# Performance work log

Measured on AMD Instinct MI355X. Metric: run time of the kernel, lower is better.

Reference implementation:

```python
import numpy as np
import jax, jax.numpy as jnp
from jax import lax

D_MODEL = 1024
BATCH = 8
SEQ = 2048
DEPTH = 4

HEAD_DIM = 64
ROPE_THETA = 10000.0
RMS_EPS = 1e-6
A_HEADS = 8
A_KV = 1
A_WINDOW = 128
A_QBLOCK = 128
B_HEADS = 8
B_KV = 2
CMP_LEN = 32
CMP_STRIDE = 16
CMP_HIDDEN = 256
SLC_LEN = 64
SLC_TOPN = 8
WIN_LEN = 512
B_QBLOCK = 128
FORCE_BONUS = 1e4
C_HEADS = 16
MOBA_BLOCK = 256
MOBA_TOPK = 3
C_QBLOCK = 32

A_QW = A_HEADS * HEAD_DIM
A_KVW = A_KV * HEAD_DIM
B_QW = B_HEADS * HEAD_DIM
B_KVW = B_KV * HEAD_DIM
B_GATEW = 3 * B_HEADS
C_W = C_HEADS * HEAD_DIM
EVEN_SIZES = (A_QW, A_KVW, A_KVW, A_QW, B_QW, B_KVW, B_KVW, B_KVW, B_KVW, B_KVW, B_KVW, B_GATEW, B_QW)
EVEN_WIDTH = A_QW + 2 * A_KVW + A_QW + B_QW + 6 * B_KVW + B_GATEW + B_QW
EVEN_OUT = A_QW + B_QW
ODD_SIZES = (C_W, C_W, C_W, C_W)
ODD_WIDTH = 4 * C_W
N_EVEN = (DEPTH + 1) // 2
N_ODD = DEPTH // 2


def _offsets(sizes):
    out, acc = [], 0
    for s in sizes[:-1]:
        acc += s
        out.append(acc)
    return out


def rms_norm(x, g):
    xf = x.astype(jnp.float32)
    y = xf * lax.rsqrt(jnp.mean(xf * xf, axis=-1, keepdims=True) + RMS_EPS)
    return (y * g.astype(jnp.float32)).astype(x.dtype)


def rope_tables(n):
    inv = ROPE_THETA ** (-jnp.arange(0, HEAD_DIM, 2, dtype=jnp.float32) / HEAD_DIM)
    ang = jnp.arange(n, dtype=jnp.float32)[:, None] * inv[None, :]
    return jnp.cos(ang), jnp.sin(ang)


def apply_rope(x, cos, sin):
    half = HEAD_DIM // 2
    xf = x.astype(jnp.float32)
    x1, x2 = xf[..., :half], xf[..., half:]
    return jnp.concatenate([x1 * cos - x2 * sin, x2 * cos + x1 * sin], axis=-1).astype(x.dtype)


def split_heads(t, n):
    b, s, _ = t.shape
    return t.reshape(b, s, n, HEAD_DIM).transpose(0, 2, 1, 3)


def merge_heads(o):
    b, h, s, d = o.shape
    return o.transpose(0, 2, 1, 3).reshape(b, s, h * d)


def masked_softmax(s, mask, sink=None):
    s = jnp.where(mask, s, -jnp.inf)
    m = jnp.max(s, axis=-1, keepdims=True)
    if sink is not None:
        m = jnp.maximum(m, sink)
    m = jnp.where(jnp.isfinite(m), m, 0.0)
    e = jnp.where(mask, jnp.exp(s - m), 0.0)
    den = jnp.sum(e, axis=-1, keepdims=True)
    if sink is not None:
        den = den + jnp.exp(sink - m)
    return e / jnp.where(den > 0, den, 1.0)


def gather_blocks(kb, idx):
    return jax.vmap(jax.vmap(lambda a, i: a[i]))(kb, idx)


def banded_attention(q, k, v, window, block, sink=None):
    b, g, r, s, d = q.shape
    nb = s // block
    n_prev = -(-(window - 1) // block)
    span = (n_prev + 1) * block
    pad = n_prev * block
    kp = jnp.pad(k, ((0, 0), (0, 0), (pad, 0), (0, 0)))
    vp = jnp.pad(v, ((0, 0), (0, 0), (pad, 0), (0, 0)))
    idx = np.arange(nb)[:, None] * block + np.arange(span)[None, :]
    kb = kp[:, :, idx]
    vb = vp[:, :, idx]
    qb = q.reshape(b, g, r, nb, block, d)
    sc = jnp.einsum('bgrnqd,bgnkd->bgrnqk', qb, kb).astype(jnp.float32) * (HEAD_DIM ** -0.5)
    qpos = np.arange(nb)[:, None] * block + np.arange(block)[None, :]
    kpos = idx - pad
    diff = qpos[:, :, None] - kpos[:, None, :]
    mask = jnp.asarray((diff >= 0) & (diff < window) & (kpos[:, None, :] >= 0))
    sk = None if sink is None else sink.astype(jnp.float32).reshape(1, g, r, 1, 1, 1)
    p = masked_softmax(sc, mask, sk)
    o = jnp.einsum('bgrnqk,bgnkd->bgrnqd', p.astype(v.dtype), vb)
    return o.reshape(b, g, r, s, d)


def swa_sink_attention(qa, ka, va, sinks, cos, sin):
    b, s, _ = qa.shape
    q = apply_rope(split_heads(qa, A_HEADS), cos, sin).reshape(b, A_KV, A_HEADS // A_KV, s, HEAD_DIM)
    k = apply_rope(split_heads(ka, A_KV), cos, sin)
    v = split_heads(va, A_KV)
    o = banded_attention(q, k, v, A_WINDOW, A_QBLOCK, sinks.reshape(A_KV, A_HEADS // A_KV))
    return merge_heads(o.reshape(b, A_HEADS, s, HEAD_DIM))


def compress_mlp(blocks, pe, w1, w2):
    b, g, nc, l, d = blocks.shape
    u = (blocks + pe).reshape(b, g, nc, l * d)
    return jax.nn.gelu(u @ w1) @ w2


def nsa_attention(qb, kc, vc, ks, vs, kw, vw, gl, pe_k, w1k, w2k, pe_v, w1v, w2v, cos, sin):
    b, s, _ = qb.shape
    rr = B_HEADS // B_KV
    scale = HEAD_DIM ** -0.5
    q = apply_rope(split_heads(qb, B_HEADS), cos, sin).reshape(b, B_KV, rr, s, HEAD_DIM)
    kc = apply_rope(split_heads(kc, B_KV), cos, sin)
    ks = apply_rope(split_heads(ks, B_KV), cos, sin)
    kw = apply_rope(split_heads(kw, B_KV), cos, sin)
    vc, vs, vw = split_heads(vc, B_KV), split_heads(vs, B_KV), split_heads(vw, B_KV)

    nc = (s - CMP_LEN) // CMP_STRIDE + 1
    cidx = np.arange(nc)[:, None] * CMP_STRIDE + np.arange(CMP_LEN)[None, :]
    k_cmp = compress_mlp(kc[:, :, cidx], pe_k, w1k, w2k)
    v_cmp = compress_mlp(vc[:, :, cidx], pe_v, w1v, w2v)
    sc = jnp.einsum('bgrsd,bgcd->bgrsc', q, k_cmp).astype(jnp.float32) * scale
    mask_c = jnp.asarray(np.arange(s)[:, None] >= cidx[None, :, -1])
    p_cmp = masked_softmax(sc, mask_c)
    o_cmp = jnp.einsum('bgrsc,bgcd->bgrsd', p_cmp.astype(v_cmp.dtype), v_cmp)

    nsb = s // SLC_LEN
    cst = cidx[:, 0]
    jj = np.arange(nsb)
    overlap = ((cst[:, None] < (jj[None, :] + 1) * SLC_LEN) & (cst[:, None] + CMP_LEN > jj[None, :] * SLC_LEN)).astype(np.float32)
    imp = jnp.einsum('bgrsc,cj->bgsj', p_cmp, jnp.asarray(overlap))
    tb = np.arange(s)[:, None] // SLC_LEN
    valid = jnp.asarray(jj[None, :] <= tb)
    forced = jnp.asarray((jj[None, :] == 0) | (jj[None, :] == tb) | (jj[None, :] == tb - 1))
    score = jnp.where(valid, jnp.where(forced, FORCE_BONUS, imp), -jnp.inf)
    top_s, top_i = lax.top_k(score, min(SLC_TOPN, nsb))
    sel_ok = top_s > -jnp.inf
    n_sel = top_i.shape[-1]
    ksb = ks.reshape(b, B_KV, nsb, SLC_LEN, HEAD_DIM)
    vsb = vs.reshape(b, B_KV, nsb, SLC_LEN, HEAD_DIM)

    def sel_chunk(ci):
        start = ci * B_QBLOCK
        qc = lax.dynamic_slice_in_dim(q, start, B_QBLOCK, axis=3)
        ic = lax.dynamic_slice_in_dim(top_i, start, B_QBLOCK, axis=2)
        okc = lax.dynamic_slice_in_dim(sel_ok, start, B_QBLOCK, axis=2)
        kg = gather_blocks(ksb, ic)
        vg = gather_blocks(vsb, ic)
        sc_ = jnp.einsum('bgrqd,bgqnkd->bgrqnk', qc, kg).astype(jnp.float32) * scale
        tpos = start + jnp.arange(B_QBLOCK)
        kpos = ic[..., None] * SLC_LEN + jnp.arange(SLC_LEN)
        msk = okc[..., None] & (kpos <= tpos[None, None, :, None, None])
        m_tot = n_sel * SLC_LEN
        p = masked_softmax(sc_.reshape(b, B_KV, rr, B_QBLOCK, m_tot), msk.reshape(b, B_KV, 1, B_QBLOCK, m_tot))
        return jnp.einsum('bgrqm,bgqmd->bgrqd', p.astype(vg.dtype), vg.reshape(b, B_KV, B_QBLOCK, m_tot, HEAD_DIM))

    o_slc = lax.map(sel_chunk, jnp.arange(s // B_QBLOCK))
    o_slc = o_slc.transpose(1, 2, 3, 0, 4, 5).reshape(b, B_KV, rr, s, HEAD_DIM)

    o_win = banded_attention(q, kw, vw, WIN_LEN, B_QBLOCK)

    g = jax.nn.sigmoid(gl.astype(jnp.float32)).reshape(b, s, B_KV, rr, 3).transpose(0, 2, 3, 1, 4).astype(q.dtype)
    o = g[..., 0:1] * o_cmp + g[..., 1:2] * o_slc + g[..., 2:3] * o_win
    return merge_heads(o.reshape(b, B_HEADS, s, HEAD_DIM))


def moba_attention(qc_, kc_, vc_, cos, sin):
    b, s, _ = qc_.shape
    scale = HEAD_DIM ** -0.5
    q = apply_rope(split_heads(qc_, C_HEADS), cos, sin)
    k = apply_rope(split_heads(kc_, C_HEADS), cos, sin)
    v = split_heads(vc_, C_HEADS)
    sp = -(-s // MOBA_BLOCK) * MOBA_BLOCK
    padw = ((0, 0), (0, 0), (0, sp - s), (0, 0))
    q, k, v = jnp.pad(q, padw), jnp.pad(k, padw), jnp.pad(v, padw)
    nblk = sp // MOBA_BLOCK
    kb = k.reshape(b, C_HEADS, nblk, MOBA_BLOCK, HEAD_DIM)
    vb = v.reshape(b, C_HEADS, nblk, MOBA_BLOCK, HEAD_DIM)
    kmean = jnp.mean(kb.astype(jnp.float32), axis=3)
    gs = jnp.einsum('bhsd,bhjd->bhsj', q.astype(jnp.float32), kmean)
    past = jnp.asarray(np.arange(nblk)[None, :] < (np.arange(sp) // MOBA_BLOCK)[:, None])
    gs = jnp.where(past, gs, -jnp.inf)
    top_s, top_i = lax.top_k(gs, min(MOBA_TOPK, nblk))
    ok = top_s > -jnp.inf
    n_sel = top_i.shape[-1]

    def chunk(ci):
        start = ci * C_QBLOCK
        qc = lax.dynamic_slice_in_dim(q, start, C_QBLOCK, axis=2)
        ic = lax.dynamic_slice_in_dim(top_i, start, C_QBLOCK, axis=2)
        okc = lax.dynamic_slice_in_dim(ok, start, C_QBLOCK, axis=2)
        kg = gather_blocks(kb, ic)
        vg = gather_blocks(vb, ic)
        s_sel = jnp.einsum('bhqd,bhqnkd->bhqnk', qc, kg).astype(jnp.float32).reshape(b, C_HEADS, C_QBLOCK, n_sel * MOBA_BLOCK)
        own = (start // MOBA_BLOCK) * MOBA_BLOCK
        kown = lax.dynamic_slice_in_dim(k, own, MOBA_BLOCK, axis=2)
        vown = lax.dynamic_slice_in_dim(v, own, MOBA_BLOCK, axis=2)
        s_own = jnp.einsum('bhqd,bhkd->bhqk', qc, kown).astype(jnp.float32)
        tpos = start + jnp.arange(C_QBLOCK)
        m_own = (own + jnp.arange(MOBA_BLOCK))[None, :] <= tpos[:, None]
        m_sel = jnp.repeat(okc, MOBA_BLOCK, axis=-1)
        mask = jnp.concatenate([m_sel, jnp.broadcast_to(m_own, (b, C_HEADS, C_QBLOCK, MOBA_BLOCK))], axis=-1)
        p = masked_softmax(jnp.concatenate([s_sel, s_own], axis=-1) * scale, mask).astype(v.dtype)
        nk = n_sel * MOBA_BLOCK
        o = jnp.einsum('bhqm,bhqmd->bhqd', p[..., :nk], vg.reshape(b, C_HEADS, C_QBLOCK, nk, HEAD_DIM))
        return o + jnp.einsum('bhqk,bhkd->bhqd', p[..., nk:], vown)

    o = lax.map(chunk, jnp.arange(sp // C_QBLOCK))
    o = o.transpose(1, 2, 0, 3, 4).reshape(b, C_HEADS, sp, HEAD_DIM)[:, :, :s]
    return merge_heads(o)


def even_mixer(h, w_in, w_out, sinks, pe_k, w1k, w2k, pe_v, w1v, w2v, cos, sin):
    proj = jnp.einsum('bsd,de->bse', h, w_in)
    qa, ka, va, za, qb, kc, vc, ks, vs, kw, vw, gb, zb = jnp.split(proj, _offsets(EVEN_SIZES), axis=-1)
    oa = swa_sink_attention(qa, ka, va, sinks, cos, sin) * jax.nn.silu(za)
    ob = nsa_attention(qb, kc, vc, ks, vs, kw, vw, gb, pe_k, w1k, w2k, pe_v, w1v, w2v, cos, sin) * jax.nn.silu(zb)
    return jnp.einsum('bse,ed->bsd', jnp.concatenate([oa, ob], axis=-1), w_out)


def odd_mixer(h, w_in, w_out, cos, sin):
    proj = jnp.einsum('bsd,de->bse', h, w_in)
# ... rest of the reference not shown
```

## Files before the change

kernel.hip:

```cpp
#include <hip/hip_runtime.h>
#include <hip/hip_cooperative_groups.h>
#include <stdint.h>
#include <stdio.h>
namespace cg = cooperative_groups;

#ifndef FUSED
#define FUSED 1
#endif
#ifndef PROBE_DUP
#define PROBE_DUP 0
#endif
#ifndef MINW
#define MINW 2
#endif

typedef unsigned short bf16_t;
typedef short bf16x8 __attribute__((ext_vector_type(8)));
typedef float f32x16 __attribute__((ext_vector_type(16)));
typedef unsigned u32x4 __attribute__((ext_vector_type(4)));
typedef float f32x4 __attribute__((ext_vector_type(4)));
#define DI __device__ __forceinline__
#define MFMA(a, b, c) __builtin_amdgcn_mfma_f32_32x32x16_bf16((a), (b), (c), 0, 0, 0)
#define NEG_INF (-__builtin_inff())

constexpr int S_ = 2048, T_ = 16384;
constexpr float SC2 = 0.125f * 1.44269504088896f;
constexpr float LOG2E = 1.44269504088896f;

constexpr size_t MBy = 1u << 20;
constexpr size_t OFF_H = 0;
constexpr size_t OFF_PROJ = 32 * MBy;
constexpr size_t OFF_WIE = 160 * MBy;
constexpr size_t OFF_WIO = 172 * MBy;
constexpr size_t OFF_WOE = 188 * MBy;
constexpr size_t OFF_WOO = 192 * MBy;
constexpr size_t OFF_W1 = 196 * MBy;
constexpr size_t OFF_W2 = 200 * MBy;
constexpr size_t OFF_ADA = 201 * MBy;
constexpr size_t OFF_ROPE = 204 * MBy;
constexpr size_t OFF_PEB = 205 * MBy;
constexpr size_t OFF_HID = 206 * MBy;
constexpr size_t OFF_KCMP = 208 * MBy;
constexpr size_t OFF_VCMPT = 208 * MBy + 512 * 1024;
constexpr size_t OFF_KMEAN = 209 * MBy;
constexpr size_t OFF_BAR = 210 * MBy;
constexpr size_t OFF_A2 = 212 * MBy;
constexpr size_t OFF_ROWSS = 245 * MBy;
constexpr size_t OFF_GG = 246 * MBy;
constexpr size_t OFF_BIAS = 247 * MBy;
constexpr size_t OFF_PART = OFF_PROJ + 96 * MBy;
constexpr size_t OFF_PEBF = OFF_PEB + 512 * 1024;
constexpr size_t E_QA = OFF_PROJ, E_ZA = OFF_PROJ + 16 * MBy, E_QB = OFF_PROJ + 32 * MBy, E_ZB = OFF_PROJ + 48 * MBy;
constexpr size_t E_KA = OFF_PROJ + 64 * MBy, E_VAT = OFF_PROJ + 66 * MBy, E_KC = OFF_PROJ + 68 * MBy, E_VC = OFF_PROJ + 72 * MBy;
constexpr size_t E_KS = OFF_PROJ + 76 * MBy, E_VST = OFF_PROJ + 80 * MBy, E_KW = OFF_PROJ + 84 * MBy, E_VWT = OFF_PROJ + 88 * MBy;
constexpr size_t E_GB = OFF_PROJ + 92 * MBy;
constexpr size_t O_Q = OFF_PROJ, O_K = OFF_PROJ + 32 * MBy, O_VT = OFF_PROJ + 64 * MBy, O_Z = OFF_PROJ + 96 * MBy;

struct Params {
  const float *x, *c, *w_ada, *b_ada, *norm_g, *w_in_even, *a_sinks, *pe_k, *w1k, *w2k, *pe_v, *w1v, *w2v, *w_out_even, *w_in_odd, *w_out_odd, *final_g;
  float* out;
  char* ws;
};

typedef __bf16 bf16v2 __attribute__((ext_vector_type(2)));
DI unsigned pk2(float lo, float hi) { bf16v2 v = {(__bf16)lo, (__bf16)hi}; return __builtin_bit_cast(unsigned, v); }
DI unsigned f2bf(float x) { return pk2(x, 0.f) & 0xffffu; }
DI float bf2f(unsigned b) { return __uint_as_float(b << 16); }
DI float bflo(unsigned u) { return __uint_as_float(u << 16); }
DI float bfhi(unsigned u) { return __uint_as_float(u & 0xffff0000u); }
DI int tidx() { int t = (int)__builtin_amdgcn_workitem_id_x(); asm volatile("" : "+v"(t)); return t; }
DI int crow(int r, int h) { return (r & 3) + 8 * (r >> 2) + 4 * h; }
DI float siluf(float z) { return z / (1.f + __expf(-z)); }
DI float ex2(float x) { return __builtin_amdgcn_exp2f(x); }

template <class ARow, class Epi>
DI void gemm_tiles(char* smem, const bf16_t* __restrict__ A, ARow arow, const bf16_t* __restrict__ Wt, int ldb, int K, int MT, int NT,
                   int vb, int nb, Epi epi, bool xcd_order = false) {
  bf16_t* As = (bf16_t*)smem;
  bf16_t* Bs = As + 128 * 72;
  const int tid = tidx(), lane = tid & 63, w = tid >> 6, wm = w >> 1, wn = w & 1;
  const int lr = tid >> 3, lc = (tid & 7) * 8;
  const int KT = K >> 6;
  const int i = lane & 31, h = lane >> 5;
  const bool xo = xcd_order && ((nb & 7) == 0) && ((MT & 7) == 0);
  const int t_start = xo ? (vb >> 3) : vb, t_step = xo ? (nb >> 3) : nb, t_total = xo ? (MT >> 3) * NT : MT * NT;
  for (int tile = t_start; tile < t_total; tile += t_step) {
    int tm, tn;
    if (xo) { const int gsz = 8 * NT, gid = tile / gsz, wi = tile - gid * gsz; tm = (vb & 7) * (MT >> 3) + gid * 8 + (wi & 7); tn = wi >> 3; }
    else { tm = tile / NT; tn = tile - tm * NT; }
    const bf16_t* ap0 = A + arow(tm * 128 + lr) + lc;
    const size_t astep = arow(tm * 128 + 32 + lr) - arow(tm * 128 + lr);
    const bf16_t* bp = Wt + (size_t)(tn * 256 + lr) * ldb + lc;
    const size_t bstep = (size_t)32 * ldb;
    u32x4 ra0, ra1, ra2, ra3, rb0, rb1, rb2, rb3, rb4, rb5, rb6, rb7;
#define GLOAD(ko)                                                                                         \
    ra0 = *(const u32x4*)(ap0 + (ko)); ra1 = *(const u32x4*)(ap0 + astep + (ko));                         \
    ra2 = *(const u32x4*)(ap0 + 2 * astep + (ko)); ra3 = *(const u32x4*)(ap0 + 3 * astep + (ko));         \
    rb0 = *(const u32x4*)(bp + (ko)); rb1 = *(const u32x4*)(bp + bstep + (ko));                           \
    rb2 = *(const u32x4*)(bp + 2 * bstep + (ko)); rb3 = *(const u32x4*)(bp + 3 * bstep + (ko));           \
    rb4 = *(const u32x4*)(bp + 4 * bstep + (ko)); rb5 = *(const u32x4*)(bp + 5 * bstep + (ko));           \
    rb6 = *(const u32x4*)(bp + 6 * bstep + (ko)); rb7 = *(const u32x4*)(bp + 7 * bstep + (ko));
    GLOAD(0)
    f32x16 acc[2][2][2];
#pragma unroll
    for (int a = 0; a < 2; ++a)
#pragma unroll
      for (int b = 0; b < 2; ++b)
#pragma unroll
        for (int c = 0; c < 2; ++c)
#pragma unroll
          for (int r = 0; r < 16; ++r) acc[a][b][c][r] = 0.f;
    for (int kt = 0; kt < KT; ++kt) {
      __syncthreads();
      *(u32x4*)(As + (lr) * 72 + lc) = ra0; *(u32x4*)(As + (32 + lr) * 72 + lc) = ra1;
      *(u32x4*)(As + (64 + lr) * 72 + lc) = ra2; *(u32x4*)(As + (96 + lr) * 72 + lc) = ra3;
      *(u32x4*)(Bs + (lr) * 72 + lc) = rb0; *(u32x4*)(Bs + (32 + lr) * 72 + lc) = rb1;
      *(u32x4*)(Bs + (64 + lr) * 72 + lc) = rb2; *(u32x4*)(Bs + (96 + lr) * 72 + lc) = rb3;
      *(u32x4*)(Bs + (128 + lr) * 72 + lc) = rb4; *(u32x4*)(Bs + (160 + lr) * 72 + lc) = rb5;
      *(u32x4*)(Bs + (192 + lr) * 72 + lc) = rb6; *(u32x4*)(Bs + (224 + lr) * 72 + lc) = rb7;
      __syncthreads();
      if (kt + 1 < KT) { const int ko = (kt + 1) * 64; GLOAD(ko) }
#pragma unroll
      for (int s = 0; s < 4; ++s) {
        bf16x8 af[2];
#pragma unroll
        for (int mi = 0; mi < 2; ++mi) af[mi] = *(const bf16x8*)(As + (wm * 64 + mi * 32 + i) * 72 + s * 16 + h * 8);
#pragma unroll
        for (int hf = 0; hf < 2; ++hf) {
          bf16x8 bfr[2];
#pragma unroll
          for (int ni = 0; ni < 2; ++ni) bfr[ni] = *(const bf16x8*)(Bs + (wn * 128 + hf * 64 + ni * 32 + i) * 72 + s * 16 + h * 8);
#pragma unroll
// ... 469 lines not shown
    else if (ct == 9) { mode = 2; dst = (bf16_t*)(ws + E_VAT) + (size_t)b * 64 * 2048 + s0; ld = 2048; }
    else if (ct < 18) { mode = 0; dst = (bf16_t*)(ws + E_ZA) + (size_t)row0 * 512 + (ct - 10) * 64; ld = 512; }
    else if (ct < 26) { mode = 1; dst = (bf16_t*)(ws + E_QB) + (size_t)row0 * 512 + (ct - 18) * 64; ld = 512; }
    else if (ct < 28) { mode = 1; dst = (bf16_t*)(ws + E_KC) + ((size_t)(b * 2 + ct - 26) * 2048 + s0) * 64; ld = 64; }
    else if (ct < 30) { mode = 0; dst = (bf16_t*)(ws + E_VC) + ((size_t)(b * 2 + ct - 28) * 2048 + s0) * 64; ld = 64; }
    else if (ct < 32) { mode = 1; dst = (bf16_t*)(ws + E_KS) + (size_t)row0 * 128 + (ct - 30) * 64; ld = 128; }
    else if (ct < 34) { mode = 2; dst = (bf16_t*)(ws + E_VST) + (size_t)(b * 2 + ct - 32) * 64 * 2048 + s0; ld = 2048; }
    else if (ct < 36) { mode = 1; dst = (bf16_t*)(ws + E_KW) + (size_t)row0 * 128 + (ct - 34) * 64; ld = 128; }
    else if (ct < 38) { mode = 2; dst = (bf16_t*)(ws + E_VWT) + (size_t)(b * 2 + ct - 36) * 64 * 2048 + s0; ld = 2048; }
    else if (ct < 46) { mode = 0; dst = (bf16_t*)(ws + E_ZB) + (size_t)row0 * 512 + (ct - 38) * 64; ld = 512; }
    else if (ct == 46) { mode = 3; dst = nullptr; ld = 0; }
    else { mode = 4; dst = nullptr; ld = 0; }
    if (mode == 0) st_rm(acc, wsm, dst, ld, lane);
    else if (mode == 1) st_rm_rope(acc, wsm, dst, ld, lane, cosT, sinT, s0);
    else if (mode == 2) st_tr(acc, wsm, dst, ld, lane, -1);
    else if (mode == 3) {
      float* GB = (float*)(ws + E_GB);
      const int t = lane & 31, h = lane >> 5;
#pragma unroll
      for (int mi = 0; mi < 2; ++mi)
#pragma unroll
        for (int a = 0; a < 3; ++a) {
          float4 o; o.x = acc[mi][0][4 * a]; o.y = acc[mi][0][4 * a + 1]; o.z = acc[mi][0][4 * a + 2]; o.w = acc[mi][0][4 * a + 3];
          *(float4*)(GB + (size_t)(row0 + 32 * mi + t) * 24 + 8 * a + 4 * h) = o;
        }
    }
  };
  gemm_tiles(smem, H, [](int r) { return (size_t)r * 1024; }, Wt, 1024, 1024, 128, 12, vb, nb, epi, true);
}
DI void phase_g1_odd(const Params& p, char* smem, int li, int vb, int nb) {
  const bf16_t* H = (const bf16_t*)(p.ws + OFF_A2);
  float* kmean = (float*)(p.ws + OFF_KMEAN) + (size_t)li * 65536;
  const float* rowss = (const float*)(p.ws + OFF_ROWSS) + (size_t)(2 * li + 1) * T_;
  const float* biasl = (const float*)(p.ws + OFF_BIAS) + (size_t)(2 * li + 1) * 8 * 4096;
  const bf16_t* Wt = (const bf16_t*)(p.ws + OFF_WIO) + (size_t)li * 4096 * 1024;
  const float* cosT = (const float*)(p.ws + OFF_ROPE);
  const float* sinT = cosT + 65536;
  char* ws = p.ws;
  auto epi = [&](f32x16 (&acc)[2][2], int row0, int col0, int lane, char* wsm) {
    const int ct = col0 >> 6, b = row0 >> 11, s0 = row0 & 2047;
    apply_rs_bias(acc, rowss, biasl + b * 4096, row0, col0, lane);
    if (ct < 32) {
      st_rm_rope(acc, wsm, (bf16_t*)(ws + (ct < 16 ? O_Q : O_K)) + (size_t)row0 * 1024 + (ct & 15) * 64, 1024, lane, cosT, sinT, s0);
      if (ct >= 16) {
        const bf16_t* img = (const bf16_t*)wsm + lane;
        float cs = 0.f;
#pragma unroll 16
        for (int r = 0; r < 64; ++r) cs += bf2f(img[r * 72]);
        atomicAdd(kmean + (((size_t)b * 16 + (ct - 16)) * 8 + (s0 >> 8)) * 64 + lane, cs * (1.f / 256.f));
      }
    }
    else if (ct < 48) st_tr(acc, wsm, (bf16_t*)(ws + O_VT) + (size_t)(b * 16 + ct - 32) * 64 * 2048 + s0, 2048, lane, -1);
    else st_rm(acc, wsm, (bf16_t*)(ws + O_Z) + (size_t)row0 * 1024 + (ct - 48) * 64, 1024, lane);
  };
  gemm_tiles(smem, H, [](int r) { return (size_t)r * 1024; }, Wt, 1024, 1024, 128, 16, vb, nb, epi, true);
}
DI void phase_out(const Params& p, char* smem, int layer, int vb, int nb) {
  const bf16_t* AO = (const bf16_t*)(p.ws + OFF_H);
  const bf16_t* Wt = (const bf16_t*)(p.ws + ((layer & 1) ? OFF_WOO : OFF_WOE)) + (size_t)(layer >> 1) * 1024 * 1024;
  const float* xin = layer == 0 ? p.x : p.out;
  float* xo = p.out;
  const float* ada = (const float*)(p.ws + OFF_ADA);
  bf16_t* A2 = (bf16_t*)(p.ws + OFF_A2);
  float* rowss = (float*)(p.ws + OFF_ROWSS) + (size_t)(layer + 1) * T_;
  const float* ggn = (const float*)(p.ws + OFF_GG) + (size_t)(layer < 3 ? layer + 1 : 3) * 8 * 1024;
  auto epi = [&](const f32x16 (&acc)[2][2], int row0, int col0, int lane, char* wsm) {
    const int t = lane & 31, h = lane >> 5, b = row0 >> 11;
    float* img = (float*)wsm;
    const int rr = lane >> 4, cc = (lane & 15) * 4;
    const f32x4 gate = *(const f32x4*)(ada + (size_t)(layer * 8 + b) * 3072 + 2048 + col0 + cc);
    const f32x4 gg = *(const f32x4*)(ggn + b * 1024 + col0 + cc);
#pragma unroll
    for (int mi = 0; mi < 2; ++mi) {
#pragma unroll
      for (int ni = 0; ni < 2; ++ni)
#pragma unroll
        for (int a = 0; a < 4; ++a) {
          f32x4 o; o[0] = acc[mi][ni][4 * a]; o[1] = acc[mi][ni][4 * a + 1]; o[2] = acc[mi][ni][4 * a + 2]; o[3] = acc[mi][ni][4 * a + 3];
          *(f32x4*)(img + t * 68 + 32 * ni + 8 * a + 4 * h) = o;
        }
      asm volatile("" ::: "memory");
      f32x4 xv[8];
#pragma unroll
      for (int ps = 0; ps < 8; ++ps) xv[ps] = __builtin_nontemporal_load((const f32x4*)(xin + (size_t)(row0 + 32 * mi + ps * 4 + rr) * 1024 + col0 + cc));
#pragma unroll
      for (int ps = 0; ps < 8; ++ps) {
        const int row = ps * 4 + rr;
        const f32x4 y = *(const f32x4*)(img + row * 68 + cc);
        const size_t o = (size_t)(row0 + 32 * mi + row) * 1024 + col0 + cc;
        const f32x4 xn = xv[ps] + gate * y;
        *(f32x4*)(xo + o) = xn;
        if (layer < 3) { uint2 a2; a2.x = pk2(xn[0] * gg[0], xn[1] * gg[1]); a2.y = pk2(xn[2] * gg[2], xn[3] * gg[3]); *(uint2*)(A2 + o) = a2; }
        float sq = xn[0] * xn[0] + xn[1] * xn[1] + xn[2] * xn[2] + xn[3] * xn[3];
        sq += __shfl_xor(sq, 1); sq += __shfl_xor(sq, 2); sq += __shfl_xor(sq, 4); sq += __shfl_xor(sq, 8);
        if ((lane & 15) == 0) atomicAdd(rowss + row0 + 32 * mi + row, sq);
      }
      asm volatile("" ::: "memory");
    }
  };
  gemm_tiles(smem, AO, [](int r) { return (size_t)r * 1024; }, Wt, 1024, 1024, 128, 4, vb, nb, epi, true);
}

DI void mlp1_tile(const Params& p, char* smem, int li, int t) {
  const int ks = t & 3, kv = t >> 6, tt = (t >> 2) & 15, lk = li * 2 + kv;
  const bf16_t* A = (const bf16_t*)(p.ws + (kv ? E_VC : E_KC)) + ks * 512;
  const bf16_t* Wt = (const bf16_t*)(p.ws + OFF_W1) + (size_t)lk * 256 * 2048 + ks * 512;
  float* part = (float*)(p.ws + OFF_PART) + (size_t)(ks * 2 + kv) * 2048 * 256;
  auto epi = [&](const f32x16 (&acc)[2][2], int row0, int col0, int lane, char* wsm) {
    const int t2 = lane & 31, h = lane >> 5;
#pragma unroll
    for (int mi = 0; mi < 2; ++mi)
#pragma unroll
      for (int ni = 0; ni < 2; ++ni)
#pragma unroll
        for (int a = 0; a < 4; ++a) {
          f32x4 o; o[0] = acc[mi][ni][4 * a]; o[1] = acc[mi][ni][4 * a + 1]; o[2] = acc[mi][ni][4 * a + 2]; o[3] = acc[mi][ni][4 * a + 3];
          *(f32x4*)(part + (size_t)(row0 + 32 * mi + t2) * 256 + col0 + 32 * ni + 8 * a + 4 * h) = o;
        }
  };
  gemm_tiles(smem, A, [](int r) { return (size_t)(r >> 7) * 131072 + (size_t)(r & 127) * 1024; }, Wt, 2048, 512, 16, 1, tt, 1 << 30, epi);
}
DI void hid_rows(const Params& p, int li, int kv, int row_base) {
  const float* part = (const float*)(p.ws + OFF_PART);
  bf16_t* Hd = (bf16_t*)(p.ws + OFF_HID);
  const int base_idx = (kv * 2048 + row_base) * 64;
  constexpr size_t PSTR = (size_t)2 * 2048 * 256;
  const float* pebf = (const float*)(p.ws + OFF_PEBF) + (li * 2 + kv) * 256;
  for (int j0 = tidx(); j0 < 128 * 64; j0 += 4 * 256) {
    f32x4 pv[4][5];
#pragma unroll
    for (int q = 0; q < 4; ++q) {
      const int idx = base_idx + j0 + q * 256;
      const size_t e = (size_t)idx * 4;
#pragma unroll
      for (int k = 0; k < 4; ++k) pv[q][k] = *(const f32x4*)(part + k * PSTR + e);
      pv[q][4] = *(const f32x4*)(pebf + (idx & 63) * 4);
    }
#pragma unroll
    for (int q = 0; q < 4; ++q) {
      const int idx = base_idx + j0 + q * 256;
      const size_t e = (size_t)idx * 4;
      const f32x4 v = (pv[q][0] + pv[q][1]) + (pv[q][2] + pv[q][3]) + pv[q][4];
      float g[4];
#pragma unroll
      for (int bb = 0; bb < 4; ++bb) {
        const float xv = v[bb];
        const float uu = 0.7978845608028654f * (xv + 0.044715f * xv * xv * xv);
        const float th = 1.f - 2.f / (__expf(2.f * uu) + 1.f);
        g[bb] = 0.5f * xv * (1.f + th);
      }
      uint2 o; o.x = pk2(g[0], g[1]); o.y = pk2(g[2], g[3]);
      *(uint2*)(Hd + e) = o;
    }
  }
  asm volatile("s_waitcnt vmcnt(0)" ::: "memory");
  __syncthreads();
}
DI void mlp2_tile(const Params& p, char* smem, int li, int t) {
  const int kv = t >> 4, tt = t & 15, lk = li * 2 + kv;
  hid_rows(p, li, kv, tt * 128);
  const bf16_t* A = (const bf16_t*)(p.ws + OFF_HID) + (size_t)kv * 2048 * 256;
  const bf16_t* Wt = (const bf16_t*)(p.ws + OFF_W2) + (size_t)lk * 256 * 256;
  bf16_t* KC = (bf16_t*)(p.ws + OFF_KCMP);
  bf16_t* VT = (bf16_t*)(p.ws + OFF_VCMPT);
  auto epi = [&](const f32x16 (&acc)[2][2], int row0, int col0, int lane, char* wsm) {
    if (col0 != 0) return;
    const int bg = row0 >> 7, c0 = row0 & 127;
// ... 93 lines not shown
}
template <class MF>
DI void att_stream(char* smem, Att& st, const bf16x8 (&qf)[4], const bf16_t* __restrict__ K, int kstride, const bf16_t* __restrict__ V, int vstride,
                   int tlo, int thi, int lane, MF& mf) {
  bf16_t* base = (bf16_t*)smem;
  u32x4 gk0, gk1, gv0, gv1;
  const int ldt = tidx(), ldr = ldt >> 3, ldc = (ldt & 7) * 8;
  __syncthreads();
  TILE_ISSUE(tlo * 64);
  TILE_STORE(base);
  TILE_ISSUE(((tlo + 1 <= thi) ? tlo + 1 : tlo) * 64);
  __syncthreads();
  for (int t = tlo; t <= thi; ++t) {
    const int cur = (t - tlo) & 1;
    bf16_t* Kb = base + cur * (2 * 64 * 72);
    bf16_t* Kn = base + (cur ^ 1) * (2 * 64 * 72);
    if (t + 1 <= thi) TILE_STORE(Kn);
    if (t + 2 <= thi) TILE_ISSUE((t + 2) * 64);
    const int c = mf.cls(t * 64);
    if (c == 1) att_tile64<1>(st, qf, Kb, Kb + 64 * 72, lane, mf);
    else if (c == 2) att_tile64<2>(st, qf, Kb, Kb + 64 * 72, lane, mf);
    else if (c == 3) att_tile64<3>(st, qf, Kb, Kb + 64 * 72, lane, mf);
    else if (c == 4) att_tile64<4>(st, qf, Kb, Kb + 64 * 72, lane, mf);
    __syncthreads();
  }
}
struct MaskWin {
  int token, t0, win, h8; int lim_hi, lim_lo; bool on;
  DI int cls(int key0) {
    if (key0 > t0 + 31 || key0 + 63 <= t0 - win) return 0;
    const bool lo_ok = key0 > t0 + 31 - win;
    if (key0 + 63 <= t0 && lo_ok) return 1;
    lim_hi = token - key0 - h8; lim_lo = token - win - key0 - h8;
    return lo_ok ? 2 : 4;
  }
};
struct MaskSel {
  unsigned sel; int token, t0, h8; int lim_hi, lim_lo; bool on;
  DI int cls(int key0) {
    on = (sel >> (key0 >> 6)) & 1u;
    const unsigned long long bal = __ballot(on);
    if (bal == 0ull || key0 > t0 + 31) return 0;
    if (key0 + 63 <= t0) return bal == ~0ull ? 1 : 3;
    lim_hi = on ? token - key0 - h8 : -1;
    return 2;
  }
};
struct MaskMoba {
  unsigned sel; int token, t0, ob, h8; int lim_hi, lim_lo; bool on;
  DI int cls(int key0) {
    if (key0 < ob * 256) {
      on = (sel >> (key0 >> 8)) & 1u;
      const unsigned long long bal = __ballot(on);
      return bal == 0ull ? 0 : (bal == ~0ull ? 1 : 3);
    }
    if (key0 > t0 + 31) return 0;
    if (key0 + 63 <= t0) return 1;
    lim_hi = token - key0 - h8;
    return 2;
  }
};

DI void swa_unit(const Params& p, char* smem, int li, int u) {
  const int lane = tidx() & 63, w = tidx() >> 6, i = lane & 31, h = lane >> 5;
  const int b = u >> 7, tt = (u >> 1) & 63, hg = u & 1, head = hg * 4 + w, t0 = tt * 32, token = t0 + i;
  const size_t grow = (size_t)b * S_ + token;
  const bf16_t* qp = (const bf16_t*)(p.ws + E_QA) + grow * 512 + head * 64 + 32 * h;
  bf16x8 qf[4];
#pragma unroll
  for (int s = 0; s < 4; ++s) qf[s] = *(const bf16x8*)(qp + 8 * s);
  const bf16_t* Kp = (const bf16_t*)(p.ws + E_KA) + (size_t)b * S_ * 64;
  const bf16_t* Vp = (const bf16_t*)(p.ws + E_VAT) + (size_t)b * 64 * S_;
  Att st;
  att_init(st, p.a_sinks[li * 8 + head] * LOG2E, h == 0 ? 1.f : 0.f);
  int k0 = t0 - 128; if (k0 < 0) k0 = 0;
  MaskWin mf{token, t0, 128, 8 * h, 0, 0, true};
  att_stream(smem, st, qf, Kp, 64, Vp, S_, k0 >> 6, t0 >> 6, lane, mf);
  const float inv = att_invl(st);
#pragma unroll
  for (int r = 0; r < 16; ++r) { st.o0[r] *= inv; st.o1[r] *= inv; }
  store_out(st.o0, st.o1, (const bf16_t*)(p.ws + E_ZA) + grow * 512 + head * 64, (bf16_t*)(p.ws + OFF_H) + grow * 1024 + head * 64, h);
}

DI void nsa_unit(const Params& p, char* smem, int u) {
  float* imp_s = (float*)smem;
  float* sc_s = imp_s + 4096;
  unsigned* sel_s = (unsigned*)(sc_s + 32 * 33);
  unsigned* uni_s = sel_s + 32;
  const int tid = tidx(), lane = tid & 63, w = tid >> 6, i = lane & 31, h = lane >> 5;
  const int b = u >> 7, g = (u >> 6) & 1, tt = u & 63, t0 = tt * 32, token = t0 + i, head = g * 4 + w, bg = b * 2 + g;
  const size_t grow = (size_t)b * S_ + token;
  __syncthreads();
  for (int k = tid; k < 4096; k += 256) imp_s[k] = 0.f;
  if (tid == 0) *uni_s = 0u;
  __syncthreads();
  const bf16_t* qp = (const bf16_t*)(p.ws + E_QB) + grow * 512 + head * 64 + 32 * h;
  bf16x8 qf[4];
#pragma unroll
  for (int s = 0; s < 4; ++s) qf[s] = *(const bf16x8*)(qp + 8 * s);
  const float* gl = (const float*)(p.ws + E_GB) + grow * 24 + head * 3;
  const float g0 = 1.f / (1.f + __expf(-gl[0])), g1 = 1.f / (1.f + __expf(-gl[1])), g2 = 1.f / (1.f + __expf(-gl[2]));

  const bf16_t* Kc = (const bf16_t*)(p.ws + OFF_KCMP) + (size_t)bg * 128 * 64;
  const bf16_t* Vc = (const bf16_t*)(p.ws + OFF_VCMPT) + (size_t)bg * 64 * 128;
  const int ntile = (t0 >> 9) + 1;
  float m = NEG_INF, l = 0.f;
  bf16x8 kcur[4];
  load_kf(kcur, Kc, 64, 0, lane);
  for (int T = 0; T < ntile; ++T) {
    bf16x8 knxt[4];
    load_kf(knxt, Kc, 64, (T + 1 < ntile ? T + 1 : 0) * 32, lane);
    const f32x16 sa = qk_mfma(kcur, qf);
#pragma unroll
    for (int s = 0; s < 4; ++s) kcur[s] = knxt[s];
    float pv[16]; float mx = NEG_INF;
#pragma unroll
    for (int r = 0; r < 16; ++r) {
      const int c = T * 32 + 16 * (r >> 3) + 8 * h + (r & 7);
      const float v = (16 * c + 31 <= token) ? sa[r] * SC2 : NEG_INF;
      pv[r] = v; mx = fmaxf(mx, v);
    }
    mx = fmaxf(mx, __shfl_xor(mx, 32));
    const float mnew = fmaxf(m, mx), msafe = (mnew == NEG_INF) ? 0.f : mnew;
    const float alpha = ex2(m - msafe);
    float sum = 0.f;
#pragma unroll
    for (int r = 0; r < 16; ++r) sum += ex2(pv[r] - msafe);
    l = l * alpha + sum; m = mnew;
  }
  l = l + __shfl_xor(l, 32);
  const float invl = l > 0.f ? 1.f / l : 0.f, msafe = (m == NEG_INF) ? 0.f : m;
  f32x16 ot0, ot1;
  {
    f32x16 oc0, oc1;
#pragma unroll
    for (int r = 0; r < 16; ++r) { oc0[r] = 0.f; oc1[r] = 0.f; }
    for (int T = 0; T < ntile; ++T) {
      bf16x8 knxt[4];
      load_kf(knxt, Kc, 64, (T + 1 < ntile ? T + 1 : T) * 32, lane);
      bf16x8 vf[2][2];
      load_v(vf, Vc, 128, T * 32, lane);
      const f32x16 sa = qk_mfma(kcur, qf);
#pragma unroll
      for (int s = 0; s < 4; ++s) kcur[s] = knxt[s];
      float pv[16];
#pragma unroll
      for (int r = 0; r < 16; ++r) {
        const int c = T * 32 + 16 * (r >> 3) + 8 * h + (r & 7);
        pv[r] = (16 * c + 31 <= token) ? ex2(sa[r] * SC2 - msafe) * invl : 0.f;
      }
#pragma unroll
      for (int s2 = 0; s2 < 2; ++s2) {
        const int j0 = 8 * T + 4 * s2 + 2 * h;
        const float a0 = pv[8 * s2] + pv[8 * s2 + 1] + pv[8 * s2 + 2] + pv[8 * s2 + 3];
        const float a1 = pv[8 * s2 + 3] + pv[8 * s2 + 4] + pv[8 * s2 + 5] + pv[8 * s2 + 6] + pv[8 * s2 + 7];
        const float a2 = pv[8 * s2 + 7];
        float* ip = imp_s + (w * 32 + i) * 32 + j0;
        atomicAdd(ip, a0);
        atomicAdd(ip + 1, a1);
        if (j0 + 2 < 32) atomicAdd(ip + 2, a2);
      }
      bf16x8 pf[2];
      pack_p(pv, pf);
#pragma unroll
      for (int s2 = 0; s2 < 2; ++s2) { oc0 = MFMA(vf[0][s2], pf[s2], oc0); oc1 = MFMA(vf[1][s2], pf[s2], oc1); }
    }
#pragma unroll
    for (int r = 0; r < 16; ++r) { ot0[r] = g0 * oc0[r]; ot1[r] = g0 * oc1[r]; }
  }
  __syncthreads();
  const int tb = t0 >> 6;
  {
    const int q = tid >> 3, sub = tid & 7;
    float v[4];
#pragma unroll
    for (int jj = 0; jj < 4; ++jj) {
      const int j = sub * 4 + jj;
      const float im = imp_s[(0 * 32 + q) * 32 + j] + imp_s[(1 * 32 + q) * 32 + j] + imp_s[(2 * 32 + q) * 32 + j] + imp_s[(3 * 32 + q) * 32 + j];
      v[jj] = (j > tb) ? NEG_INF : ((j == 0 || j == tb || j == tb - 1) ? 1e4f : im);
    }
    unsigned msk = 0u;
#pragma unroll 1
    for (int rnd = 0; rnd < 8; ++rnd) {
      float best = NEG_INF; int bi = 99;
#pragma unroll
      for (int jj = 0; jj < 4; ++jj) if (v[jj] > best) { best = v[jj]; bi = sub * 4 + jj; }
#pragma unroll
      for (int o = 1; o < 8; o <<= 1) {
        const float ob = __shfl_xor(best, o); const int oi = __shfl_xor(bi, o);
        if (ob > best || (ob == best && oi < bi)) { best = ob; bi = oi; }
      }
      if (best > NEG_INF) {
        msk |= 1u << bi;
#pragma unroll
        for (int jj = 0; jj < 4; ++jj) if (sub * 4 + jj == bi) v[jj] = NEG_INF;
      }
    }
    if (sub == 0) sel_s[q] = msk;
  }
  __syncthreads();
  const unsigned sel = sel_s[i];
  {
    const bf16_t* Kp = (const bf16_t*)(p.ws + E_KS) + (size_t)b * S_ * 128 + g * 64;
    const bf16_t* Vp = (const bf16_t*)(p.ws + E_VST) + (size_t)bg * 64 * S_;
    Att st; att_init(st, NEG_INF, 0.f);
    MaskSel mf{sel, token, t0, 8 * h, 0, 0, true};
    att_stream(smem, st, qf, Kp, 128, Vp, S_, 0, tb, lane, mf);
    const float inv = att_invl(st) * g1;
#pragma unroll
    for (int r = 0; r < 16; ++r) { ot0[r] += inv * st.o0[r]; ot1[r] += inv * st.o1[r]; }
  }
  {
    const bf16_t* Kp = (const bf16_t*)(p.ws + E_KW) + (size_t)b * S_ * 128 + g * 64;
    const bf16_t* Vp = (const bf16_t*)(p.ws + E_VWT) + (size_t)bg * 64 * S_;
    Att st; att_init(st, NEG_INF, 0.f);
    int k0 = t0 - 512; if (k0 < 0) k0 = 0;
    MaskWin mf{token, t0, 512, 8 * h, 0, 0, true};
    att_stream(smem, st, qf, Kp, 128, Vp, S_, k0 >> 6, tb, lane, mf);
    const float inv = att_invl(st) * g2;
#pragma unroll
    for (int r = 0; r < 16; ++r) { ot0[r] += inv * st.o0[r]; ot1[r] += inv * st.o1[r]; }
  }
  store_out(ot0, ot1, (const bf16_t*)(p.ws + E_ZB) + grow * 512 + head * 64, (bf16_t*)(p.ws + OFF_H) + grow * 1024 + 512 + head * 64, h);
}

DI void kmean_unit(const Params& p, char* smem, int u) {
  float* red = (float*)smem;
  const int tid = tidx(), lane = tid & 63, w = tid >> 6;
  const int b = u >> 6, j = (u >> 3) & 7, cgp = u & 7, col = cgp * 128 + lane * 2;
  const bf16_t* kp = (const bf16_t*)(p.ws + O_K) + ((size_t)b * S_ + j * 256 + w * 64) * 1024 + col;
  float a0 = 0.f, a1 = 0.f;
#pragma unroll 8
  for (int t = 0; t < 64; ++t) { const unsigned v = *(const unsigned*)(kp + (size_t)t * 1024); a0 += bflo(v); a1 += bfhi(v); }
  __syncthreads();
  red[w * 128 + lane * 2] = a0; red[w * 128 + lane * 2 + 1] = a1;
  __syncthreads();
  if (tid < 128) {
    const float v = (red[tid] + red[128 + tid] + red[256 + tid] + red[384 + tid]) * (1.f / 256.f);
    const int c = cgp * 128 + tid, head = c >> 6, d = c & 63;
    ((float*)(p.ws + OFF_KMEAN))[(((size_t)b * 16 + head) * 8 + j) * 64 + d] = v;
  }
}
DI void moba_unit(const Params& p, char* smem, int li, int u) {
  const int lane = tidx() & 63, w = tidx() >> 6, i = lane & 31, h = lane >> 5;
  const int b = u >> 8, head = (u >> 4) & 15, chunk = u & 15, t0 = chunk * 128 + w * 32, token = t0 + i, ob = t0 >> 8;
  const size_t grow = (size_t)b * S_ + token;
  const bf16_t* qp = (const bf16_t*)(p.ws + O_Q) + grow * 1024 + head * 64 + 32 * h;
  bf16x8 qf[4];
#pragma unroll
  for (int s = 0; s < 4; ++s) qf[s] = *(const bf16x8*)(qp + 8 * s);
  const float* km = (const float*)(p.ws + OFF_KMEAN) + (size_t)li * 65536 + ((size_t)b * 16 + head) * 8 * 64 + 32 * h;
  float gs[7];
#pragma unroll
  for (int j = 0; j < 7; ++j) {
    float a = 0.f;
    if (j < ob) {
#pragma unroll
      for (int s = 0; s < 4; ++s) {
        const float4 k0 = *(const float4*)(km + j * 64 + 8 * s), k1 = *(const float4*)(km + j * 64 + 8 * s + 4);
        union { bf16x8 v; unsigned uu[4]; } t; t.v = qf[s];
        a += bflo(t.uu[0]) * k0.x + bfhi(t.uu[0]) * k0.y + bflo(t.uu[1]) * k0.z + bfhi(t.uu[1]) * k0.w;
        a += bflo(t.uu[2]) * k1.x + bfhi(t.uu[2]) * k1.y + bflo(t.uu[3]) * k1.z + bfhi(t.uu[3]) * k1.w;
      }
      a += __shfl_xor(a, 32);
    }
    gs[j] = a;
  }
  unsigned sel = 0u;
  if (ob <= 3) sel = (1u << ob) - 1u;
  else {
#pragma unroll
    for (int rnd = 0; rnd < 3; ++rnd) {
      float best = NEG_INF; int bi = 0;
#pragma unroll
      for (int j = 0; j < 7; ++j) if (j < ob && !((sel >> j) & 1u) && gs[j] > best) { best = gs[j]; bi = j; }
      sel |= 1u << bi;
    }
  }
  const bf16_t* Kp = (const bf16_t*)(p.ws + O_K) + (size_t)b * S_ * 1024 + head * 64;
  const bf16_t* Vp = (const bf16_t*)(p.ws + O_VT) + (size_t)(b * 16 + head) * 64 * S_;
  Att st; att_init(st, NEG_INF, 0.f);
  MaskMoba mf{sel, token, t0, ob, 8 * h, 0, 0, true};
  att_stream(smem, st, qf, Kp, 1024, Vp, S_, 0, chunk * 2 + 1, lane, mf);
  const float inv = att_invl(st);
#pragma unroll
  for (int r = 0; r < 16; ++r) { st.o0[r] *= inv; st.o1[r] *= inv; }
  store_out(st.o0, st.o1, (const bf16_t*)(p.ws + O_Z) + grow * 1024 + head * 64, (bf16_t*)(p.ws + OFF_H) + grow * 1024 + head * 64, h);
}

enum { PH_P0 = 0, PH_NORM, PH_G1, PH_E3, PH_E4, PH_E5, PH_O3, PH_O4, PH_OUT, PH_FINAL, PH_E4A };

typedef const Params __attribute__((address_space(4))) * KParamPtr;
DI void run_phase(char* smem, int ph, int layer, int vb, int nb) {
#if defined(__HIP_DEVICE_COMPILE__)
  KParamPtr kp = (KParamPtr)__builtin_amdgcn_kernarg_segment_ptr();
  asm volatile("" : "+s"(kp), "+s"(vb), "+s"(nb), "+s"(layer));
  Params p;
  __builtin_memcpy(&p, kp, sizeof(Params));
#else
  Params p{};
#endif
  const int li = layer >> 1;
  switch (ph) {
#if !defined(ONLY) || ONLY == 0
    case PH_P0: phase_p0(p, smem, vb, nb); break;
#endif
#if !defined(ONLY) || ONLY == 1
    case PH_NORM: phase_prep0(p, smem, vb, nb); break;
#endif
#if !defined(ONLY) || ONLY == 2
    case PH_G1: if (layer & 1) phase_g1_odd(p, smem, li, vb, nb); else phase_g1_even(p, smem, li, vb, nb); break;
#endif
#if !defined(ONLY) || ONLY == 3
    case PH_E3:
      if (nb > 256) {
        if (vb < 128) mlp1_tile(p, smem, li, vb);
        else for (int u = vb - 128; u < 1024; u += nb - 128) swa_unit(p, smem, li, u);
      } else {
        for (int u = vb; u < 128 + 1024; u += nb) { if (u < 128) mlp1_tile(p, smem, li, u); else swa_unit(p, smem, li, u - 128); }
      }
      break;
#endif
#if !defined(ONLY) || ONLY == 4
    case PH_E4: for (int u = vb; u < 32; u += nb) mlp2_tile(p, smem, li, u); break;
#endif
#if !defined(ONLY) || ONLY == 5
    case PH_E5:
      for (int r = 0; r * nb < 1024; ++r) {
        const int idx = r * nb + ((r & 1) ? nb - 1 - vb : vb);
        if (idx >= 1024) continue;
        const int tt = 63 - (idx >> 4), bgi = idx & 15;
        nsa_unit(p, smem, (bgi << 6) | tt);
      }
      break;
#endif
#if !defined(ONLY) || ONLY == 6
    case PH_O3: for (int u = vb; u < 512; u += nb) kmean_unit(p, smem, u); break;
#endif
#if !defined(ONLY) || ONLY == 7
    case PH_O4:
      for (int r = 0; r * nb < 2048; ++r) {
        const int idx = r * nb + ((r & 1) ? nb - 1 - vb : vb);
        if (idx >= 2048) continue;
        const int chunk = 15 - (idx >> 7), bh = idx & 127;
        moba_unit(p, smem, li, (bh << 4) | chunk);
      }
      break;
#endif
#if !defined(ONLY) || ONLY == 8
    case PH_OUT: phase_out(p, smem, layer, vb, nb); break;
#endif
#if !defined(ONLY) || ONLY == 9
    case PH_FINAL: phase_final(p, vb, nb); break;
#endif
#if !defined(ONLY) || ONLY == 10
    case PH_E4A: break;
#endif
  }
}

constexpr int SMEM_BYTES = 55296;

template <int PH>
__global__ void __launch_bounds__(256, MINW) phase_kernel(Params p, int layer) {
  __shared__ __attribute__((aligned(16))) char smem[SMEM_BYTES];
  run_phase(smem, PH, layer, blockIdx.x, gridDim.x);
}

#define XB_TMO      128
#define XB_XCNT(j)  (256  + 64 * (j))
#define XB_XSUB(j)  (1280 + 64 * (j))
#define XB_XGEN(j)  (2304 + 64 * (j))
#define XB_TOP      3328
#define XB_TOPGEN   3392
#define XCD_BAR_WORDS 3456
#define XB_SPIN_CAP (1u << 18)
#define LAS __attribute__((address_space(3)))
DI unsigned xb_ld(unsigned* p) { return __hip_atomic_load(p, __ATOMIC_RELAXED, __HIP_MEMORY_SCOPE_AGENT); }
DI unsigned xb_add(unsigned* p, unsigned v) { return __hip_atomic_fetch_add(p, v, __ATOMIC_RELAXED, __HIP_MEMORY_SCOPE_AGENT); }
DI unsigned xb_xcc_id() { return (unsigned)__builtin_amdgcn_s_getreg((3 << 11) | 20) & 0xFu; }
#define XB_SPIN(cond, bar) do { unsigned _sp = 0; while (cond) { __builtin_amdgcn_s_sleep(1); \
    if ((++_sp & 255u) == 0u) { if (xb_ld(&(bar)[XB_TMO])) break; if (_sp > XB_SPIN_CAP) { atomicAdd(&(bar)[XB_TMO], 1u); break; } } } } while (0)
struct XcdBarrier { unsigned* bar; unsigned x; volatile LAS unsigned* st; };
DI XcdBarrier xcd_barrier_post(unsigned* bar, volatile LAS unsigned* st) {
  XcdBarrier b; b.bar = bar; b.x = xb_xcc_id(); b.st = st;
  if (threadIdx.x == 0) (void)xb_add(&bar[XB_XCNT(b.x)], 1u);
  return b;
}
DI void xcd_barrier_complete(unsigned* bar, unsigned x, unsigned& nloc, unsigned& nx) {
  const unsigned G = gridDim.x * gridDim.y * gridDim.z;
  unsigned sum, cnt, mine, sp = 0u;
  for (;;) {
    sum = 0u; cnt = 0u; mine = 0u;
#pragma unroll
    for (unsigned j = 0; j < 16; ++j) { const unsigned c = xb_ld(&bar[XB_XCNT(j)]); sum += c; cnt += (c > 0u) ? 1u : 0u; mine = (j == x) ? c : mine; }
    if (sum == G) break;
    __builtin_amdgcn_s_sleep(1);
    if ((++sp & 255u) == 0u) { if (xb_ld(&bar[XB_TMO])) break; if (sp > XB_SPIN_CAP) { atomicAdd(&bar[XB_TMO], 1u); break; } }
  }
  nloc = mine > 0u ? mine : 1u; nx = cnt > 0u ? cnt : 1u;
}
DI void xcd_barrier(const XcdBarrier& b) {
  asm volatile("s_waitcnt vmcnt(0)" ::: "memory");
  __syncthreads();
  if (threadIdx.x == 0) {
    unsigned* bar = b.bar;
    __builtin_amdgcn_s_waitcnt(0);
// ... 101 lines not shown
```

Before: 1.834 ms.

## Move NSA sliding-window branch into the mlp2 phase and drop nontemporal x loads

The sliding-window branch of native sparse attention is split out into its own unit that runs during the mlp2 phase on blocks that would otherwise sit idle (only 32 mlp2 tiles exist). It writes a gated bf16 partial output to a new workspace region, which the later NSA unit reads and adds instead of recomputing. This shortens the critical NSA phase and fills idle blocks, at the cost of an extra bf16 round trip and rounding of that partial sum. Separately, the residual x load in the output-projection epilogue switches from nontemporal to a normal load.

New measurement: 1.818 ms. About the same (-0.9%).

```diff
diff --git a/kernel.hip b/kernel.hip
--- a/kernel.hip
+++ b/kernel.hip
@@ -18,6 +18,7 @@
 typedef short bf16x8 __attribute__((ext_vector_type(8)));
 typedef float f32x16 __attribute__((ext_vector_type(16)));
 typedef unsigned u32x4 __attribute__((ext_vector_type(4)));
+typedef unsigned u32x2 __attribute__((ext_vector_type(2)));
 typedef float f32x4 __attribute__((ext_vector_type(4)));
 #define DI __device__ __forceinline__
 #define MFMA(a, b, c) __builtin_amdgcn_mfma_f32_32x32x16_bf16((a), (b), (c), 0, 0, 0)
@@ -48,6 +49,7 @@
 constexpr size_t OFF_ROWSS = 245 * MBy;
 constexpr size_t OFF_GG = 246 * MBy;
 constexpr size_t OFF_BIAS = 247 * MBy;
+constexpr size_t OFF_OWIN = OFF_PROJ + 112 * MBy;
 constexpr size_t OFF_PART = OFF_PROJ + 96 * MBy;
 constexpr size_t OFF_PEBF = OFF_PEB + 512 * 1024;
 constexpr size_t E_QA = OFF_PROJ, E_ZA = OFF_PROJ + 16 * MBy, E_QB = OFF_PROJ + 32 * MBy, E_ZB = OFF_PROJ + 48 * MBy;
@@ -683,7 +685,7 @@
       asm volatile("" ::: "memory");
       f32x4 xv[8];
 #pragma unroll
-      for (int ps = 0; ps < 8; ++ps) xv[ps] = __builtin_nontemporal_load((const f32x4*)(xin + (size_t)(row0 + 32 * mi + ps * 4 + rr) * 1024 + col0 + cc));
+      for (int ps = 0; ps < 8; ++ps) xv[ps] = *(const f32x4*)(xin + (size_t)(row0 + 32 * mi + ps * 4 + rr) * 1024 + col0 + cc);
 #pragma unroll
       for (int ps = 0; ps < 8; ++ps) {
         const int row = ps * 4 + rr;
@@ -943,6 +945,33 @@
   store_out(st.o0, st.o1, (const bf16_t*)(p.ws + E_ZA) + grow * 512 + head * 64, (bf16_t*)(p.ws + OFF_H) + grow * 1024 + head * 64, h);
 }
 
+DI void nsa_win_unit(const Params& p, char* smem, int u) {
+  const int tid = tidx(), lane = tid & 63, w = tid >> 6, i = lane & 31, h = lane >> 5;
+  const int b = u >> 7, g = (u >> 6) & 1, tt = u & 63, t0 = tt * 32, token = t0 + i, head = g * 4 + w, bg = b * 2 + g;
+  const size_t grow = (size_t)b * S_ + token;
+  const bf16_t* qp = (const bf16_t*)(p.ws + E_QB) + grow * 512 + head * 64 + 32 * h;
+  bf16x8 qf[4];
+#pragma unroll
+  for (int s = 0; s < 4; ++s) qf[s] = *(const bf16x8*)(qp + 8 * s);
+  const float gl2 = ((const float*)(p.ws + E_GB))[grow * 24 + head * 3 + 2];
+  const float g2 = 1.f / (1.f + __expf(-gl2));
+  const bf16_t* Kp = (const bf16_t*)(p.ws + E_KW) + (size_t)b * S_ * 128 + g * 64;
+  const bf16_t* Vp = (const bf16_t*)(p.ws + E_VWT) + (size_t)bg * 64 * S_;
+  Att st; att_init(st, NEG_INF, 0.f);
+  int k0 = t0 - 512; if (k0 < 0) k0 = 0;
+  MaskWin mf{token, t0, 512, 8 * h, 0, 0, true};
+  att_stream(smem, st, qf, Kp, 128, Vp, S_, k0 >> 6, t0 >> 6, lane, mf);
+  const float inv = att_invl(st) * g2;
+  bf16_t* ow = (bf16_t*)(p.ws + OFF_OWIN) + grow * 512 + head * 64 + 4 * h;
+#pragma unroll
+  for (int a = 0; a < 4; ++a) {
+    u32x2 o0, o1;
+    o0[0] = pk2(st.o0[4 * a] * inv, st.o0[4 * a + 1] * inv); o0[1] = pk2(st.o0[4 * a + 2] * inv, st.o0[4 * a + 3] * inv);
+    o1[0] = pk2(st.o1[4 * a] * inv, st.o1[4 * a + 1] * inv); o1[1] = pk2(st.o1[4 * a + 2] * inv, st.o1[4 * a + 3] * inv);
+    *(u32x2*)(ow + 8 * a) = o0;
+    *(u32x2*)(ow + 32 + 8 * a) = o1;
+  }
+}
 DI void nsa_unit(const Params& p, char* smem, int u) {
   float* imp_s = (float*)smem;
   float* sc_s = imp_s + 4096;
@@ -1072,15 +1101,15 @@
     for (int r = 0; r < 16; ++r) { ot0[r] += inv * st.o0[r]; ot1[r] += inv * st.o1[r]; }
   }
   {
-    const bf16_t* Kp = (const bf16_t*)(p.ws + E_KW) + (size_t)b * S_ * 128 + g * 64;
-    const bf16_t* Vp = (const bf16_t*)(p.ws + E_VWT) + (size_t)bg * 64 * S_;
-    Att st; att_init(st, NEG_INF, 0.f);
-    int k0 = t0 - 512; if (k0 < 0) k0 = 0;
-    MaskWin mf{token, t0, 512, 8 * h, 0, 0, true};
-    att_stream(smem, st, qf, Kp, 128, Vp, S_, k0 >> 6, tb, lane, mf);
-    const float inv = att_invl(st) * g2;
-#pragma unroll
-    for (int r = 0; r < 16; ++r) { ot0[r] += inv * st.o0[r]; ot1[r] += inv * st.o1[r]; }
+    const bf16_t* ow = (const bf16_t*)(p.ws + OFF_OWIN) + grow * 512 + head * 64 + 4 * h;
+    u32x2 wv[8];
+#pragma unroll
+    for (int k = 0; k < 8; ++k) wv[k] = *(const u32x2*)(ow + 32 * (k >> 2) + 8 * (k & 3));
+#pragma unroll
+    for (int a = 0; a < 4; ++a) {
+      ot0[4 * a] += bflo(wv[a][0]); ot0[4 * a + 1] += bfhi(wv[a][0]); ot0[4 * a + 2] += bflo(wv[a][1]); ot0[4 * a + 3] += bfhi(wv[a][1]);
+      ot1[4 * a] += bflo(wv[4 + a][0]); ot1[4 * a + 1] += bfhi(wv[4 + a][0]); ot1[4 * a + 2] += bflo(wv[4 + a][1]); ot1[4 * a + 3] += bfhi(wv[4 + a][1]);
+    }
   }
   store_out(ot0, ot1, (const bf16_t*)(p.ws + E_ZB) + grow * 512 + head * 64, (bf16_t*)(p.ws + OFF_H) + grow * 1024 + 512 + head * 64, h);
 }
@@ -1183,7 +1212,21 @@
       break;
 #endif
 #if !defined(ONLY) || ONLY == 4
-    case PH_E4: for (int u = vb; u < 32; u += nb) mlp2_tile(p, smem, li, u); break;
+    case PH_E4:
+      if (nb > 64) {
+        if (vb < 32) mlp2_tile(p, smem, li, vb);
+        else {
+          const int W = nb - 32, vw = vb - 32;
+          for (int r = 0; r * W < 1024; ++r) {
+            const int k = r * W + ((r & 1) ? W - 1 - vw : vw);
+            if (k < 1024) nsa_win_unit(p, smem, ((k & 15) << 6) | (63 - (k >> 4)));
+          }
+        }
+      } else {
+        for (int u = vb; u < 32; u += nb) mlp2_tile(p, smem, li, u);
+        for (int k = vb; k < 1024; k += nb) nsa_win_unit(p, smem, ((k & 15) << 6) | (63 - (k >> 4)));
+      }
+      break;
 #endif
 #if !defined(ONLY) || ONLY == 5
     case PH_E5:
```
